# Kernel optimization log

Hardware: AMD Instinct MI355X
Metric: run time of the kernel (lower is better)

Reference implementation:

```python
"""Hybrid autoregressive decoder trunk (DEPTH layers).

Each layer (pre-RMSNorm before every sub-layer, plain residual adds):
  1. h += 1/2 * SwiGLU_1(norm(h))                        (macaron first half-step)
  2. h += W_out [ S5-SSM group | Diff-attention group ]   (parallel head groups reading one
     normalised input through ONE combined input projection; outputs concatenated)
  3. h += CrossAttn(norm(h), norm(mem))                   (4 heads into 256 memory tokens)
  4. h += 1/2 * SwiGLU_2(norm(h))                        (macaron second half-step)
final RMSNorm.

Inputs: x (BATCH, SEQ, D_MODEL), mem (BATCH, MEM_LEN, D_MODEL), per-layer parameters stacked
along a leading DEPTH axis, one T5 relative-bias table (NUM_BUCKETS, DIFF_HEADS) shared by all layers.
Output: (BATCH, SEQ, D_MODEL).
"""
import math
import jax, jax.numpy as jnp
from jax import lax


D_MODEL = 1024
BATCH = 4
SEQ = 8192
DEPTH = 2

MEM_LEN = 256
SSM_WIDTH = D_MODEL // 2
SSM_GROUP = 16
SSM_GROUPS = SSM_WIDTH // SSM_GROUP
SSM_STATE = 64
DIFF_WIDTH = D_MODEL - SSM_WIDTH
DIFF_HEADS = 4
DIFF_V_DIM = DIFF_WIDTH // DIFF_HEADS
DIFF_QK_DIM = DIFF_V_DIM // 2
MIX_WIDTH = SSM_WIDTH + DIFF_WIDTH
IN_PROJ_WIDTH = SSM_WIDTH + 3 * DIFF_WIDTH
XATTN_HEADS = 4
XATTN_HEAD_DIM = D_MODEL // XATTN_HEADS
D_FF = ((8 * D_MODEL // 3 + 127) // 128) * 128
NUM_BUCKETS = 32
MAX_DISTANCE = 128
Q_BLOCK = 128
EPS = 1e-6


def rms_norm(x, gain):
    x32 = x.astype(jnp.float32)
    y = x32 * lax.rsqrt(jnp.mean(x32 * x32, axis=-1, keepdims=True) + EPS)
    return (y * gain.astype(jnp.float32)).astype(x.dtype)


def swiglu(x, w_gate, w_up, w_down):
    return (jax.nn.silu(x @ w_gate) * (x @ w_up)) @ w_down


def rel_bucket(rel):
    """T5 unidirectional bucket of distance rel = q_pos - k_pos (negative -> bucket 0, masked later)."""
    n = jnp.maximum(rel, 0)
    max_exact = NUM_BUCKETS // 2
    n_f = jnp.maximum(n, 1).astype(jnp.float32)
    large = max_exact + (jnp.log(n_f / max_exact) / math.log(MAX_DISTANCE / max_exact)
                         * (NUM_BUCKETS - max_exact)).astype(jnp.int32)
    large = jnp.minimum(large, NUM_BUCKETS - 1)
    return jnp.where(n < max_exact, n, large)


def s5_scan(u, lam_re, lam_im, b_re, b_im, c_re, c_im, d, log_dt):
    """u: (B, L, G, H) real. Complex diagonal state (G, P) per group, ZOH discretisation.
    Returns Re(C state) + D * u, shape (B, L, G, H), float32."""
    f32 = jnp.float32
    u32 = u.astype(f32)
    lam = lax.complex(jnp.minimum(lam_re.astype(f32), -1e-4), lam_im.astype(f32))
    dt = jnp.exp(log_dt.astype(f32))[:, None]
    lam_bar = jnp.exp(lam * dt)
    b = lax.complex(b_re.astype(f32), b_im.astype(f32))
    b_bar = ((lam_bar - 1.0) / lam)[:, :, None] * b
    bu = jnp.einsum('gph,blgh->blgp', b_bar, u32.astype(jnp.complex64))
    a = jnp.broadcast_to(lam_bar, (1, u.shape[1]) + lam_bar.shape)

    def combine(e_i, e_j):
        a_i, b_i = e_i
        a_j, b_j = e_j
        return a_j * a_i, a_j * b_i + b_j

    _, states = lax.associative_scan(combine, (a, bu), axis=1)
    c = lax.complex(c_re.astype(f32), c_im.astype(f32))
    return jnp.real(jnp.einsum('ghp,blgp->blgh', c, states)) + d.astype(f32) * u32


def diff_attention(q, k, v, lam, rel_bias):
    """Causal differential attention swept over 128-query blocks.
    q, k: (B, L, H, 2, dqk); v: (B, L, H, dv); lam scalar; rel_bias (NUM_BUCKETS, H)."""
    f32 = jnp.float32
    B, L = q.shape[0], q.shape[1]
    nb = L // Q_BLOCK
    scale = DIFF_QK_DIM ** -0.5
    k32 = k.astype(f32)
    v32 = v.astype(f32)
    q_blocks = q.astype(f32).reshape(B, nb, Q_BLOCK, DIFF_HEADS, 2, DIFF_QK_DIM).transpose(1, 0, 2, 3, 4, 5)
    starts = jnp.arange(nb, dtype=jnp.int32) * Q_BLOCK
    k_pos = jnp.arange(L, dtype=jnp.int32)
    table = rel_bias.astype(f32)

    def block(args):
        qb, start = args
        rel = (start + jnp.arange(Q_BLOCK, dtype=jnp.int32))[:, None] - k_pos[None, :]
        bias = table[rel_bucket(rel)].transpose(2, 0, 1)
        s = jnp.einsum('bqhmd,bkhmd->bhmqk', qb, k32) * scale + bias[None, :, None]
        s = jnp.where(rel >= 0, s, -jnp.inf)
        p = jax.nn.softmax(s, axis=-1)
        a = p[:, :, 0] - lam * p[:, :, 1]
        return jnp.einsum('bhqk,bkhe->bqhe', a, v32)

    out = lax.map(block, (q_blocks, starts))
    return out.transpose(1, 0, 2, 3, 4).reshape(B, L, DIFF_HEADS, DIFF_V_DIM)


def hybrid_mixer(u, w_in, lam_re, lam_im, b_re, b_im, c_re, c_im, d, log_dt, w_glu, b_glu,
                 ssm_out_norm, lq1, lk1, lq2, lk2, subln, w_out, rel_bias, lam_init):
    f32 = jnp.float32
    B, L, _ = u.shape
    z = u @ w_in
    o0 = SSM_WIDTH
    ssm_in = z[..., :o0].reshape(B, L, SSM_GROUPS, SSM_GROUP)
    q = z[..., o0:o0 + DIFF_WIDTH].reshape(B, L, DIFF_HEADS, 2, DIFF_QK_DIM)
    k = z[..., o0 + DIFF_WIDTH:o0 + 2 * DIFF_WIDTH].reshape(B, L, DIFF_HEADS, 2, DIFF_QK_DIM)
    v = z[..., o0 + 2 * DIFF_WIDTH:].reshape(B, L, DIFF_HEADS, DIFF_V_DIM)

    y = s5_scan(ssm_in, lam_re, lam_im, b_re, b_im, c_re, c_im, d, log_dt).reshape(B, L, SSM_WIDTH)
    y = jax.nn.gelu(y).astype(u.dtype) @ w_glu + b_glu
    y_val, y_gate = jnp.split(y, 2, axis=-1)
    y_ssm = rms_norm(y_val * jax.nn.sigmoid(y_gate), ssm_out_norm)

    lam = (jnp.exp(jnp.sum(lq1.astype(f32) * lk1.astype(f32)))
           - jnp.exp(jnp.sum(lq2.astype(f32) * lk2.astype(f32))) + lam_init)
    o = diff_attention(q, k, v, lam, rel_bias)
    o = rms_norm(o, subln) * (1.0 - lam_init)
    y_attn = o.reshape(B, L, DIFF_WIDTH).astype(u.dtype)

    return jnp.concatenate([y_ssm.astype(u.dtype), y_attn], axis=-1) @ w_out


def memory_cross_attention(hq, m, wq, wkv, wo):
    f32 = jnp.float32
    B, L, _ = hq.shape
    q = (hq @ wq).reshape(B, L, XATTN_HEADS, XATTN_HEAD_DIM)
    kv = (m @ wkv).reshape(B, m.shape[1], 2, XATTN_HEADS, XATTN_HEAD_DIM)
    s = jnp.einsum('bqhd,bkhd->bhqk', q.astype(f32), kv[:, :, 0].astype(f32)) * XATTN_HEAD_DIM ** -0.5
    p = jax.nn.softmax(s, axis=-1)
    o = jnp.einsum('bhqk,bkhd->bqhd', p, kv[:, :, 1].astype(f32)).astype(hq.dtype)
    return o.reshape(B, L, D_MODEL) @ wo


def setup_inputs(seed: int = 0) -> dict:
    key = jax.random.key(seed)
    ks = jax.random.split(key, 40)
    f32 = jnp.float32

    def nrm(k, shape, scale):
        return jax.random.normal(k, shape, f32) * scale

    def gain(k, shape):
        return 1.0 + 0.01 * jax.random.normal(k, shape, f32)

    Lr, D, F, G, P, H = DEPTH, D_MODEL, D_FF, SSM_GROUPS, SSM_STATE, SSM_GROUP
    lam_im0 = jnp.broadcast_to(math.pi * jnp.arange(P, dtype=f32), (Lr, G, P))
    return {
        "x": nrm(ks[0], (BATCH, SEQ, D), 1.0),
        "mem": nrm(ks[1], (BATCH, MEM_LEN, D), 1.0),
        "rel_bias": nrm(ks[2], (NUM_BUCKETS, DIFF_HEADS), 0.5),
        "ffn1_norm": gain(ks[3], (Lr, D)),
        "ffn1_w_gate": nrm(ks[4], (Lr, D, F), D ** -0.5),
        "ffn1_w_up": nrm(ks[5], (Lr, D, F), D ** -0.5),
        "ffn1_w_down": nrm(ks[6], (Lr, F, D), F ** -0.5),
        "mix_norm": gain(ks[7], (Lr, D)),
        "w_in": nrm(ks[8], (Lr, D, IN_PROJ_WIDTH), D ** -0.5),
        "ssm_lambda_re": -0.5 + 0.01 * jax.random.normal(ks[9], (Lr, G, P), f32),
        "ssm_lambda_im": lam_im0 + 0.01 * jax.random.normal(ks[10], (Lr, G, P), f32),
        "ssm_b_re": nrm(ks[11], (Lr, G, P, H), (2.0 * H) ** -0.5),
        "ssm_b_im": nrm(ks[12], (Lr, G, P, H), (2.0 * H) ** -0.5),
        "ssm_c_re": nrm(ks[13], (Lr, G, H, P), (2.0 * P) ** -0.5),
        "ssm_c_im": nrm(ks[14], (Lr, G, H, P), (2.0 * P) ** -0.5),
        "ssm_d": nrm(ks[15], (Lr, G, H), 1.0),
        "ssm_log_dt": jax.random.uniform(ks[16], (Lr, G), f32, math.log(1e-3), math.log(1e-1)),
        "ssm_w_glu": nrm(ks[17], (Lr, SSM_WIDTH, 2 * SSM_WIDTH), SSM_WIDTH ** -0.5),
        "ssm_b_glu": nrm(ks[18], (Lr, 2 * SSM_WIDTH), 0.01),
        "ssm_out_norm": gain(ks[19], (Lr, SSM_WIDTH)),
        "diff_lambda_q1": nrm(ks[20], (Lr, DIFF_QK_DIM), 0.1),
        "diff_lambda_k1": nrm(ks[21], (Lr, DIFF_QK_DIM), 0.1),
        "diff_lambda_q2": nrm(ks[22], (Lr, DIFF_QK_DIM), 0.1),
        "diff_lambda_k2": nrm(ks[23], (Lr, DIFF_QK_DIM), 0.1),
        "diff_subln": gain(ks[24], (Lr, DIFF_V_DIM)),
        "w_out": nrm(ks[25], (Lr, MIX_WIDTH, D), MIX_WIDTH ** -0.5),
        "xattn_norm": gain(ks[26], (Lr, D)),
        "mem_norm": gain(ks[27], (Lr, D)),
        "xattn_wq": nrm(ks[28], (Lr, D, D), D ** -0.5),
        "xattn_wkv": nrm(ks[29], (Lr, D, 2 * D), D ** -0.5),
        "xattn_wo": nrm(ks[30], (Lr, D, D), D ** -0.5),
        "ffn2_norm": gain(ks[31], (Lr, D)),
        "ffn2_w_gate": nrm(ks[32], (Lr, D, F), D ** -0.5),
        "ffn2_w_up": nrm(ks[33], (Lr, D, F), D ** -0.5),
        "ffn2_w_down": nrm(ks[34], (Lr, F, D), F ** -0.5),
        "final_norm": gain(ks[35], (D,)),
    }


def reference(x, mem, rel_bias, ffn1_norm, ffn1_w_gate, ffn1_w_up, ffn1_w_down, mix_norm, w_in,
              ssm_lambda_re, ssm_lambda_im, ssm_b_re, ssm_b_im, ssm_c_re, ssm_c_im, ssm_d,
              ssm_log_dt, ssm_w_glu, ssm_b_glu, ssm_out_norm, diff_lambda_q1, diff_lambda_k1,
              diff_lambda_q2, diff_lambda_k2, diff_subln, w_out, xattn_norm, mem_norm, xattn_wq,
              xattn_wkv, xattn_wo, ffn2_norm, ffn2_w_gate, ffn2_w_up, ffn2_w_down, final_norm):
    h = x
    for l in range(DEPTH):
        lam_init = 0.8 - 0.6 * math.exp(-0.3 * l)
        h = h + 0.5 * swiglu(rms_norm(h, ffn1_norm[l]), ffn1_w_gate[l], ffn1_w_up[l], ffn1_w_down[l])
        h = h + hybrid_mixer(rms_norm(h, mix_norm[l]), w_in[l], ssm_lambda_re[l], ssm_lambda_im[l],
                             ssm_b_re[l], ssm_b_im[l], ssm_c_re[l], ssm_c_im[l], ssm_d[l],
                             ssm_log_dt[l], ssm_w_glu[l], ssm_b_glu[l], ssm_out_norm[l],
                             diff_lambda_q1[l], diff_lambda_k1[l], diff_lambda_q2[l],
                             diff_lambda_k2[l], diff_subln[l], w_out[l], rel_bias, lam_init)
        h = h + memory_cross_attention(rms_norm(h, xattn_norm[l]), rms_norm(mem, mem_norm[l]),
                                       xattn_wq[l], xattn_wkv[l], xattn_wo[l])
        h = h + 0.5 * swiglu(rms_norm(h, ffn2_norm[l]), ffn2_w_gate[l], ffn2_w_up[l], ffn2_w_down[l])
    return rms_norm(h, final_norm)
```

## Files before the change

kernel.hip:

```cpp
#include <hip/hip_runtime.h>
#include <hip/hip_cooperative_groups.h>
#include <cstdio>
#include <cstdint>
namespace cg = cooperative_groups;

#define LAS __attribute__((address_space(3)))
typedef unsigned short bf16_t;
typedef short bf16x8 __attribute__((ext_vector_type(8)));
typedef float f32x4 __attribute__((ext_vector_type(4)));
typedef float f32x2 __attribute__((ext_vector_type(2)));
typedef unsigned u32x4 __attribute__((ext_vector_type(4)));
typedef unsigned u32x2 __attribute__((ext_vector_type(2)));
typedef __bf16 bf16x2_t __attribute__((ext_vector_type(2)));

#ifndef PROBE
#define PROBE 0
#endif
#ifndef ATT_VAR
#define ATT_VAR 0
#endif
#ifndef DEBUG_CHECK
#define DEBUG_CHECK 0
#endif

// ... 450 lines not shown
#pragma unroll
                    for (int n = 0; n < 2; ++n)
#pragma unroll
                        for (int j = 0; j < 4; ++j) v = fmaxf(v, acc[ai][bj][m][n][j]);
                v = fq_max(v);
                const int rl = ai * 128 + wr * 64 + m * 16 + fr;
                if (fq == 0) red[rl * 4 + wc] = v;
            }
        asm volatile("s_waitcnt lgkmcnt(0)" ::: "memory"); __builtin_amdgcn_s_barrier(); asm volatile("" ::: "memory");
#pragma unroll
        for (int ai = 0; ai < 2; ++ai)
#pragma unroll
            for (int m = 0; m < 4; ++m) {
                const int rl = ai * 128 + wr * 64 + m * 16 + fr;
                const f32x4 r4 = *(const LAS f32x4*)(red + rl * 4);
                const float M = fmaxf(fmaxf(r4[0], r4[1]), fmaxf(r4[2], r4[3]));
                float s = 0.f;
#pragma unroll
                for (int bj = 0; bj < 2; ++bj)
#pragma unroll
                    for (int n = 0; n < 2; ++n)
#pragma unroll
                        for (int j = 0; j < 4; ++j) { const float p = fast_exp2(acc[ai][bj][m][n][j] - M); acc[ai][bj][m][n][j] = p; s += p; }
                s = fq_sum(s);
                if (fq == 0) red[1024 + rl * 4 + wc] = s;
            }
        asm volatile("s_waitcnt lgkmcnt(0)" ::: "memory"); __builtin_amdgcn_s_barrier(); asm volatile("" ::: "memory");
#pragma unroll
        for (int ai = 0; ai < 2; ++ai)
#pragma unroll
            for (int m = 0; m < 4; ++m) {
                const int rl = ai * 128 + wr * 64 + m * 16 + fr;
                const f32x4 r4 = *(const LAS f32x4*)(red + 1024 + rl * 4);
                const float inv = 1.f / ((r4[0] + r4[1]) + (r4[2] + r4[3]));
                const size_t row = (size_t)b * SEQ + u.pm * 256 + rl;
#pragma unroll
                for (int bj = 0; bj < 2; ++bj)
                    *(u32x4*)(P + row * D + h * 256 + bj * 128 + wc * 32 + 8 * fq) = pack8(acc[ai][bj][m][0] * inv, acc[ai][bj][m][1] * inv);
            }
    }
};
struct EpiNull {
    static constexpr bool AFTER_DRAIN = false, HAS_RS = false;
    float* sink;
    __device__ __forceinline__ void operator()(AccRef acc, const Unit& u, int wr, int wc, int fr, int fq) const {
        float t = 0.f;
#pragma unroll
        for (int ai = 0; ai < 2; ++ai)
#pragma unroll
            for (int bj = 0; bj < 2; ++bj)
#pragma unroll
                for (int m = 0; m < 4; ++m)
#pragma unroll
                    for (int n = 0; n < 2; ++n) t += acc[ai][bj][m][n][0] + acc[ai][bj][m][n][1] + acc[ai][bj][m][n][2] + acc[ai][bj][m][n][3];
        if (t == 12345.678f) sink[u.pm] = t;
    }
};
struct EpiPV {
    static constexpr bool AFTER_DRAIN = false, HAS_RS = false;
    bf16_t* O;
    __device__ __forceinline__ void operator()(AccRef acc, const Unit& u, int wr, int wc, int fr, int fq) const {
        const int b = u.bz >> 2, h = u.bz & 3;
#pragma unroll
        for (int ai = 0; ai < 2; ++ai)
#pragma unroll
            for (int m = 0; m < 4; ++m) {
                const size_t row = (size_t)b * SEQ + u.pm * 256 + ai * 128 + wr * 64 + m * 16 + fr;
#pragma unroll
                for (int bj = 0; bj < 2; ++bj)
                    *(u32x4*)(O + row * D + h * 256 + bj * 128 + wc * 32 + 8 * fq) = pack8(acc[ai][bj][m][0], acc[ai][bj][m][1]);
            }
    }
};
struct EpiSsm1 {
    static constexpr bool AFTER_DRAIN = true, HAS_RS = false;
    bf16_t* up; const float *lam_re, *lam_im, *log_dt;
    __device__ __forceinline__ void operator()(AccRef, const Unit&, int, int, int, int) const {}
    __device__ __forceinline__ void fused(AccRef acc, const Unit& u, int wr, int wc, int fr, int fq, LAS unsigned char* lds, int wid, int lane) const {
        LAS float* L = (LAS float*)lds;
#pragma unroll
        for (int ai = 0; ai < 2; ++ai)
#pragma unroll
            for (int m = 0; m < 4; ++m) {
                const int rl = ai * 128 + wr * 64 + m * 16 + fr;
#pragma unroll
                for (int n = 0; n < 2; ++n) { const int col = wc * 32 + 8 * fq + 4 * n; *(LAS f32x4*)(L + rl * 128 + (col ^ ((rl & 15) << 3))) = acc[ai][0][m][n]; }
            }
        __syncthreads();
        {
            const int g = u.bz & 31, p = lane;
            const float dtc = expf(log_dt[g]) * (float)CH;
            const float lr = fminf(lam_re[g * NP + p], -1e-4f), li = lam_im[g * NP + p];
            float sn, cs; const float mag = expf(lr * dtc); sincosf(li * dtc, &sn, &cs);
            const float ar = mag * cs, aim = mag * sn;
            const float mag32 = expf(lr * dtc * 32.f); float sn32, cs32; sincosf(li * dtc * 32.f, &sn32, &cs32);
            const float br = mag32 * cs32, bim = mag32 * sn32;
            LAS f32x2* Eb = (LAS f32x2*)(lds + LDS_RED);
            const int c0 = wid * 32;
            float xr = 0.f, xi = 0.f;
            for (int c = c0; c < c0 + 32; ++c) {
                const f32x2 l2 = *(const LAS f32x2*)(L + c * 128 + ((2 * p) ^ ((c & 15) << 3)));
                const float nr = ar * xr - aim * xi + l2[0], ni = ar * xi + aim * xr + l2[1]; xr = nr; xi = ni; }
            Eb[wid * 64 + p] = (f32x2){xr, xi};
            __syncthreads();
            xr = 0.f; xi = 0.f;
            for (int v = 0; v < wid; ++v) { const f32x2 e = Eb[v * 64 + p]; const float nr = br * xr - bim * xi + e[0], ni = br * xi + bim * xr + e[1]; xr = nr; xi = ni; }
            unsigned* dst = (unsigned*)(up + (size_t)u.bz * NCH * UPW + 512) + p;
            for (int c = c0; c < c0 + 32; ++c) {
                dst[(size_t)c * (UPW / 2)] = cvtpk(xr, xi);
                const f32x2 l2 = *(const LAS f32x2*)(L + c * 128 + ((2 * p) ^ ((c & 15) << 3)));
                const float nr = ar * xr - aim * xi + l2[0], ni = ar * xi + aim * xr + l2[1]; xr = nr; xi = ni; }
        }
        __syncthreads();
    }
};

struct GainSpec { const float* g1; const float* g2; float g2s; };
__device__ __forceinline__ float gain_of(const GainSpec& gs, int k) {
    if (!gs.g1) return 1.f;
    if (gs.g2 && k >= 512) return gs.g2[(k - 512) & 127] * gs.g2s;
    return gs.g1[k];
}
__device__ __forceinline__ void transpose_item(const float* W, int K, int N, bf16_t* WT, bool il, int nh, int hb, const GainSpec gs, LAS float* scr, int item, int lane) {
    const int nblk = N / 32, kb = item / nblk, nb = item % nblk, k0 = 64 * kb, n0 = 32 * nb;
    float tv[32];
#pragma unroll
    for (int i = 0; i < 32; ++i) { const int kk = 2 * i + (lane >> 5); tv[i] = W[(size_t)(k0 + kk) * N + n0 + (lane & 31)]; }
#pragma unroll
    for (int i = 0; i < 32; ++i) { const int kk = 2 * i + (lane >> 5); scr[kk * 33 + (lane & 31)] = tv[i] * gain_of(gs, k0 + kk); }
    asm volatile("s_waitcnt lgkmcnt(0)" ::: "memory");
    const int c = lane & 7;
#pragma unroll
    for (int j = 0; j < 4; ++j) { const int n = (lane >> 3) + 8 * j; const LAS float* s = scr + (8 * c) * 33 + n;
        u32x4 o; o.x = cvtpk(s[0 * 33], s[1 * 33]); o.y = cvtpk(s[2 * 33], s[3 * 33]); o.z = cvtpk(s[4 * 33], s[5 * 33]); o.w = cvtpk(s[6 * 33], s[7 * 33]);
        int row = n0 + n; if (il) { const int jj = row % nh, half = hb + row / nh; row = (jj >> 7) * 256 + half * 128 + (jj & 127); }
        *(u32x4*)(WT + (size_t)row * K + k0 + 8 * c) = o; }
    asm volatile("s_waitcnt lgkmcnt(0)" ::: "memory");
}

__device__ __forceinline__ void ssm_matrices(KArgsP a, int l, int g, LAS unsigned char* lds, bf16_t* Bm, bf16_t* Mt) {
    int tid = threadIdx.x; asm volatile("" : "+v"(tid));
    LAS f32x2* lamtab = (LAS f32x2*)lds;
    LAS f32x2* cc = (LAS f32x2*)(lds + 16896);
    LAS f32x2* bb = (LAS f32x2*)(lds + 16896 + 8192);
    LAS float* Kt = (LAS float*)(lds + 16896 + 16384);
    const float* lam_re = a->in[9] + (size_t)(l * NG + g) * NP; const float* lam_im = a->in[10] + (size_t)(l * NG + g) * NP;
    const float* b_re = a->in[11] + (size_t)(l * NG + g) * NP * 16; const float* b_im = a->in[12] + (size_t)(l * NG + g) * NP * 16;
    const float* c_re = a->in[13] + (size_t)(l * NG + g) * 16 * NP; const float* c_im = a->in[14] + (size_t)(l * NG + g) * 16 * NP;
    const float* dd = a->in[15] + (size_t)(l * NG + g) * 16;
    const float dt = expf(a->in[16][l * NG + g]);
    for (int idx = tid; idx < 33 * 64; idx += 512) { const int tau = idx >> 6, p = idx & 63;
        const float lr = fminf(lam_re[p], -1e-4f), li = lam_im[p]; const float zr = lr * dt * (float)tau, zi = li * dt * (float)tau;
        const float mag = expf(zr); float sn, cs; sincosf(zi, &sn, &cs); lamtab[idx] = (f32x2){mag * cs, mag * sn}; }
    for (int idx = tid; idx < 1024; idx += 512) {
        cc[idx] = (f32x2){c_re[idx], c_im[idx]};
        const int p = idx >> 4;
        const float lr = fminf(lam_re[p], -1e-4f), li = lam_im[p]; const float mag = expf(lr * dt); float sn, cs; sincosf(li * dt, &sn, &cs);
        const float ar = mag * cs - 1.f, ai = mag * sn, den = 1.f / (lr * lr + li * li);
        const float qr = (ar * lr + ai * li) * den, qi = (ai * lr - ar * li) * den;
        const float br = b_re[idx], bi = b_im[idx];
        bb[idx] = (f32x2){qr * br - qi * bi, qr * bi + qi * br};
    }
    __syncthreads();
    for (int idx = tid; idx < 32 * 256; idx += 512) { const int tau = idx >> 8, ho = (idx >> 4) & 15, hi = idx & 15; float s = 0.f;
        for (int p = 0; p < NP; ++p) { const f32x2 c = cc[ho * 64 + p], lm = lamtab[tau * 64 + p], b = bb[p * 16 + hi];
            const float wr_ = c[0] * lm[0] - c[1] * lm[1], wi_ = c[0] * lm[1] + c[1] * lm[0]; s += wr_ * b[0] - wi_ * b[1]; }
        if (tau == 0 && ho == hi) s += dd[ho];
        Kt[idx] = s; }
    __syncthreads();
    for (int ch = tid; ch < 512 * 80; ch += 512) { const int n = ch / 80, kc = ch % 80, t = n >> 4, ho = n & 15, k0 = kc * 8; float v[8];
        if (k0 < 512) { const int s = k0 >> 4, hi0 = k0 & 15;
#pragma unroll
            for (int j = 0; j < 8; ++j) v[j] = (s <= t) ? Kt[(t - s) * 256 + ho * 16 + hi0 + j] : 0.f;
        } else { const int p0 = (k0 - 512) >> 1;
#pragma unroll
            for (int j = 0; j < 4; ++j) { const f32x2 c = cc[ho * 64 + p0 + j], lm = lamtab[(t + 1) * 64 + p0 + j];
                v[2 * j] = c[0] * lm[0] - c[1] * lm[1]; v[2 * j + 1] = -(c[0] * lm[1] + c[1] * lm[0]); } }
        u32x4 o; o.x = cvtpk(v[0], v[1]); o.y = cvtpk(v[2], v[3]); o.z = cvtpk(v[4], v[5]); o.w = cvtpk(v[6], v[7]);
        *(u32x4*)(Mt + (size_t)n * UPW + k0) = o; }
    for (int ch = tid; ch < 256 * 64; ch += 512) { const int n = ch >> 6, k0 = (ch & 63) * 8; float v[8];
        if (n < 128) { const int p = n >> 1, ri = n & 1, s = k0 >> 4, hi0 = k0 & 15; const f32x2 lm = lamtab[(CH - 1 - s) * 64 + p];
#pragma unroll
            for (int j = 0; j < 8; ++j) { const f32x2 b = bb[p * 16 + hi0 + j]; v[j] = ri ? (lm[0] * b[1] + lm[1] * b[0]) : (lm[0] * b[0] - lm[1] * b[1]); }
        } else {
#pragma unroll
            for (int j = 0; j < 8; ++j) v[j] = 0.f; }
        u32x4 o; o.x = cvtpk(v[0], v[1]); o.y = cvtpk(v[2], v[3]); o.z = cvtpk(v[4], v[5]); o.w = cvtpk(v[6], v[7]);
        *(u32x4*)(Bm + (size_t)n * 512 + k0) = o; }
    __syncthreads();
}

__device__ __forceinline__ void prologue(KArgsP a, LAS unsigned char* lds, int G) {
    unsigned char* ws = a->ws;
    int tid = threadIdx.x; asm volatile("" : "+v"(tid));
    const int lane = tid & 63, wave = tid >> 6, bid = blockIdx.x;
    for (int it = bid; it < DEPTH * NG; it += G) { const int l = it >> 5, g = it & 31;
        ssm_matrices(a, l, g, lds, (bf16_t*)(ws + WS_W + l * W_LAYER + W_BM) + (size_t)g * 256 * 512, (bf16_t*)(ws + WS_W + l * W_LAYER + W_MT) + (size_t)g * 512 * UPW); }
    if (bid == 0) {
        float* sm = (float*)(ws + WS_SMALL);
        if (tid < 128) { const int l = tid >> 6, i = tid & 63;
            const float d1 = wave_sum(a->in[20][l * 64 + i] * a->in[21][l * 64 + i]), d2 = wave_sum(a->in[22][l * 64 + i] * a->in[23][l * 64 + i]);
            if (i == 0) sm[l] = expf(d1) - expf(d2) + (0.8f - 0.6f * expf(-0.3f * (float)l)); }
        for (int idx = tid; idx < 4 * 132; idx += 512) { const int h = idx / 132, n = idx % 132; int bk;
            if (n < 16) bk = n; else { const float nf = (float)n; int lg = 16 + (int)(logf(nf / 16.f) / 2.0794415416798357f * 16.f); bk = lg < 31 ? lg : 31; }
            sm[16 + idx] = a->in[2][bk * 4 + h] * LOG2E; }
    }
    { LAS float* scr = (LAS float*)(lds + wave * 16384);
      const int gw = bid * 8 + wave, NGW = G * 8;
      const int nssm = (G > DEPTH * NG) ? DEPTH * NG : 0;
      for (int it = (bid - nssm) * 8 + wave; bid >= nssm && it < DEPTH * 12288; it += (G - nssm) * 8) {
          const int l = it / 12288; int r = it % 12288; unsigned char* wl = ws + WS_W + l * W_LAYER;
          const GainSpec none{nullptr, nullptr, 0.f};
          if (r < 1408) { transpose_item(a->in[4] + (size_t)l * D * FF, D, FF, (bf16_t*)(wl + W_GU1), true, FF, 0, GainSpec{a->in[3] + l * D, nullptr, 0.f}, scr, r, lane); continue; } r -= 1408;
          if (r < 1408) { transpose_item(a->in[5] + (size_t)l * D * FF, D, FF, (bf16_t*)(wl + W_GU1), true, FF, 1, GainSpec{a->in[3] + l * D, nullptr, 0.f}, scr, r, lane); continue; } r -= 1408;
          if (r < 1408) { transpose_item(a->in[6] + (size_t)l * FF * D, FF, D, (bf16_t*)(wl + W_D1), false, 1, 0, none, scr, r, lane); continue; } r -= 1408;
          if (r < 1408) { transpose_item(a->in[32] + (size_t)l * D * FF, D, FF, (bf16_t*)(wl + W_GU2), true, FF, 0, GainSpec{a->in[31] + l * D, nullptr, 0.f}, scr, r, lane); continue; } r -= 1408;
          if (r < 1408) { transpose_item(a->in[33] + (size_t)l * D * FF, D, FF, (bf16_t*)(wl + W_GU2), true, FF, 1, GainSpec{a->in[31] + l * D, nullptr, 0.f}, scr, r, lane); continue; } r -= 1408;
          if (r < 1408) { transpose_item(a->in[34] + (size_t)l * FF * D, FF, D, (bf16_t*)(wl + W_D2), false, 1, 0, none, scr, r, lane); continue; } r -= 1408;
          if (r < 1024) { transpose_item(a->in[8] + (size_t)l * D * 2048, D, 2048, (bf16_t*)(wl + W_IN), false, 1, 0, GainSpec{a->in[7] + l * D, nullptr, 0.f}, scr, r, lane); continue; } r -= 1024;
          if (r < 256) { transpose_item(a->in[17] + (size_t)l * 512 * 1024, 512, 1024, (bf16_t*)(wl + W_GLU), true, 512, 0, none, scr, r, lane); continue; } r -= 256;
          if (r < 512) { transpose_item(a->in[25] + (size_t)l * D * D, D, D, (bf16_t*)(wl + W_OUT), false, 1, 0, GainSpec{a->in[19] + l * 512, a->in[24] + l * 128, 1.f - (0.8f - 0.6f * expf(-0.3f * (float)l))}, scr, r, lane); continue; } r -= 512;
          if (r < 512) { transpose_item(a->in[28] + (size_t)l * D * D, D, D, (bf16_t*)(wl + W_Q), false, 1, 0, GainSpec{a->in[26] + l * D, nullptr, 0.f}, scr, r, lane); continue; } r -= 512;
          if (r < 1024) { transpose_item(a->in[29] + (size_t)l * D * 2048, D, 2048, (bf16_t*)(wl + W_KV), false, 1, 0, none, scr, r, lane); continue; } r -= 1024;
          transpose_item(a->in[30] + (size_t)l * D * D, D, D, (bf16_t*)(wl + W_O), false, 1, 0, none, scr, r, lane);
      }
      for (int row = gw; row < T + DEPTH * BATCH * MEM; row += NGW) {
          const bool ismem = row >= T; const int mr = row - T, l = mr >> 10, mrow = mr & 1023;
          const float* src = ismem ? a->in[1] + (size_t)mrow * D : a->in[0] + (size_t)row * D;
          f32x4 v[4]; float s = 0.f;
#pragma unroll
          for (int j = 0; j < 4; ++j) { v[j] = *((const f32x4*)src + lane + 64 * j); s += (v[j][0] * v[j][0] + v[j][1] * v[j][1]) + (v[j][2] * v[j][2] + v[j][3] * v[j][3]); }
          s = wave_sum(s);
          if (!ismem) { if (lane < 16) ((float*)(ws + WS_SS))[(size_t)row * 16 + lane] = lane == 0 ? s : 0.f;
#pragma unroll
              for (int j = 0; j < 4; ++j) *((u32x2*)(ws + WS_HB + (size_t)row * D * 2) + lane + 64 * j) = (u32x2){cvtpk(v[j][0], v[j][1]), cvtpk(v[j][2], v[j][3])};
          } else { const float rs = rsqrtf(s * (1.f / D) + EPS); const float* gn = a->in[27] + l * D;
#pragma unroll
              for (int j = 0; j < 4; ++j) { const f32x4 gg = *((const f32x4*)gn + lane + 64 * j);
                  *((u32x2*)(ws + WS_MEMN + ((size_t)l * 1024 + mrow) * D * 2) + lane + 64 * j) = (u32x2){cvtpk(v[j][0] * rs * gg[0], v[j][1] * rs * gg[1]), cvtpk(v[j][2] * rs * gg[2], v[j][3] * rs * gg[3])}; }
          }
      }
    }
}

constexpr int AT_KROW = 256, AT_VROW = 128, AT_KBUF = 64 * AT_KROW, AT_VBUF = 128 * AT_VROW;
constexpr int AT_NBUF = 3, AT_K0 = 0, AT_V0 = AT_NBUF * AT_KBUF, AT_BIAS = AT_V0 + AT_NBUF * AT_VBUF;

__device__ __forceinline__ void at_tile(LAS unsigned char* Kb, LAS unsigned char* Vb, const LAS float* biasl, int r, int g, int k0, int qw0, int qrow, float cfar,
                                        const bf16x8 (&qf)[2][2], float (&mrow)[2], f32x4 (&ol)[2], f32x4 (&o)[2][8], bool first) {
    f32x4 s[2][4];
    const bool far = (qw0 - (k0 + 63)) >= 128;
    const float cf = far ? cfar : 0.f;
    const float ci0 = first ? cf : cf - mrow[0], ci1 = first ? cf : cf - mrow[1];
    bf16x8 kfa[8], kfb[8];
#pragma unroll
    for (int kb = 0; kb < 4; ++kb)
#pragma unroll
        for (int ks = 0; ks < 2; ++ks) kfa[kb * 2 + ks] = *(const LAS bf16x8*)(Kb + (kb * 16 + r) * AT_KROW + (((ks * 4 + g) ^ r) * 16));
    __builtin_amdgcn_sched_barrier(0);
#pragma unroll
    for (int kb = 0; kb < 4; ++kb)
#pragma unroll
        for (int ks = 0; ks < 2; ++ks) kfb[kb * 2 + ks] = *(const LAS bf16x8*)(Kb + (kb * 16 + r) * AT_KROW + (((8 + ks * 4 + g) ^ r) * 16));
    __builtin_amdgcn_sched_barrier(0);
#pragma unroll
    for (int kb = 0; kb < 4; ++kb) s[0][kb] = __builtin_amdgcn_mfma_f32_16x16x32_bf16(kfa[kb * 2], qf[0][0], (f32x4){ci0, ci0, ci0, ci0}, 0, 0, 0);
#pragma unroll
    for (int kb = 0; kb < 4; ++kb) s[0][kb] = __builtin_amdgcn_mfma_f32_16x16x32_bf16(kfa[kb * 2 + 1], qf[0][1], s[0][kb], 0, 0, 0);
    __builtin_amdgcn_sched_barrier(0);
    bf16x8 vf[16];
#pragma unroll
    for (int db = 0; db < 4; ++db)
#pragma unroll
        for (int kk = 0; kk < 2; ++kk) vf[db * 2 + kk] = *(const LAS bf16x8*)(Vb + (db * 16 + r) * AT_VROW + (((kk * 4 + g) ^ (r >> 1)) * 16));
    __builtin_amdgcn_sched_barrier(0);
#pragma unroll
    for (int kb = 0; kb < 4; ++kb) s[1][kb] = __builtin_amdgcn_mfma_f32_16x16x32_bf16(kfb[kb * 2], qf[1][0], (f32x4){ci1, ci1, ci1, ci1}, 0, 0, 0);
#pragma unroll
    for (int kb = 0; kb < 4; ++kb) s[1][kb] = __builtin_amdgcn_mfma_f32_16x16x32_bf16(kfb[kb * 2 + 1], qf[1][1], s[1][kb], 0, 0, 0);
    __builtin_amdgcn_sched_barrier(0);
    if (!far) {
        float badd[4][4];
#pragma unroll
        for (int kb = 0; kb < 4; ++kb)
#pragma unroll
            for (int j = 0; j < 4; ++j) { const int key = k0 + (kb >> 1) * 32 + g * 8 + (kb & 1) * 4 + j, dist = qrow - key;
                const int idx = dist < 0 ? 0 : (dist > 128 ? 128 : dist);
                badd[kb][j] = biasl[idx]; }
#pragma unroll
        for (int kb = 0; kb < 4; ++kb)
#pragma unroll
            for (int j = 0; j < 4; ++j) { const int key = k0 + (kb >> 1) * 32 + g * 8 + (kb & 1) * 4 + j;
                const float ad = (qrow >= key) ? badd[kb][j] : -INFINITY;
                s[0][kb][j] += ad; s[1][kb][j] += ad; }
    }
    float mx[2];
#pragma unroll
    for (int m = 0; m < 2; ++m) {
        float v = max3f(s[m][0][0], s[m][0][1], s[m][0][2]);
        v = max3f(v, s[m][0][3], s[m][1][0]); v = max3f(v, s[m][1][1], s[m][1][2]); v = max3f(v, s[m][1][3], s[m][2][0]);
        v = max3f(v, s[m][2][1], s[m][2][2]); v = max3f(v, s[m][2][3], s[m][3][0]); v = max3f(v, s[m][3][1], s[m][3][2]); v = max2f(v, s[m][3][3]);
        mx[m] = xl_max(v);
    }
    if (first || __any(max2f(mx[0], mx[1]) > 6.0f)) {
#pragma unroll
        for (int m = 0; m < 2; ++m) {
            const float delta = first ? mx[m] : fmaxf(mx[m], 0.f), alpha = first ? 0.f : fast_exp2(-delta);
            mrow[m] = first ? delta : mrow[m] + delta;
            ol[m] = ol[m] * alpha;
#pragma unroll
            for (int db = 0; db < 8; ++db) o[m][db] = o[m][db] * alpha;
#pragma unroll
            for (int kb = 0; kb < 4; ++kb) s[m][kb] = s[m][kb] - delta;
        }
    }
#pragma unroll
    for (int kb = 0; kb < 4; ++kb)
#pragma unroll
        for (int j = 0; j < 4; ++j) s[0][kb][j] = fast_exp2(s[0][kb][j]);
    bf16x8 pf0[2], pf1[2];
#pragma unroll
    for (int kk = 0; kk < 2; ++kk) { const u32x4 pw = pack8(s[0][2 * kk], s[0][2 * kk + 1]); pf0[kk] = __builtin_bit_cast(bf16x8, pw); }
    __builtin_amdgcn_sched_barrier(0);
#pragma unroll
    for (int db = 4; db < 8; ++db)
#pragma unroll
        for (int kk = 0; kk < 2; ++kk) vf[db * 2 + kk] = *(const LAS bf16x8*)(Vb + (db * 16 + r) * AT_VROW + (((kk * 4 + g) ^ (r >> 1)) * 16));
    __builtin_amdgcn_sched_barrier(0);
#pragma unroll
    for (int i = 0; i < 16; ++i) {
        const int db = i >> 1, kk = i & 1;
        o[0][db] = __builtin_amdgcn_mfma_f32_16x16x32_bf16(vf[db * 2 + kk], pf0[kk], o[0][db], 0, 0, 0);
        s[1][i >> 2][i & 3] = fast_exp2(s[1][i >> 2][i & 3]);
        __builtin_amdgcn_sched_barrier(0);
    }
    const short one = (short)0x3F80; const bf16x8 ones = {one, one, one, one, one, one, one, one};
    ol[0] = __builtin_amdgcn_mfma_f32_16x16x32_bf16(ones, pf0[0], ol[0], 0, 0, 0);
    ol[0] = __builtin_amdgcn_mfma_f32_16x16x32_bf16(ones, pf0[1], ol[0], 0, 0, 0);
#pragma unroll
    for (int kk = 0; kk < 2; ++kk) { const u32x4 pw = pack8(s[1][2 * kk], s[1][2 * kk + 1]); pf1[kk] = __builtin_bit_cast(bf16x8, pw); }
    __builtin_amdgcn_sched_barrier(0);
#pragma unroll
    for (int kk = 0; kk < 2; ++kk)
#pragma unroll
        for (int db = 0; db < 8; ++db) o[1][db] = __builtin_amdgcn_mfma_f32_16x16x32_bf16(vf[db * 2 + kk], pf1[kk], o[1][db], 0, 0, 0);
    ol[1] = __builtin_amdgcn_mfma_f32_16x16x32_bf16(ones, pf1[0], ol[1], 0, 0, 0);
    ol[1] = __builtin_amdgcn_mfma_f32_16x16x32_bf16(ones, pf1[1], ol[1], 0, 0, 0);
    __builtin_amdgcn_sched_barrier(0);
}

__device__ __forceinline__ void attn_qblock(int b, int h, int q0, float lam, LAS unsigned char* lds, const bf16_t* qbuf, const bf16_t* kbuf, const bf16_t* vT, bf16_t* mix, const float* bias_g, const float* ssm_sq, bool var) {
    int tid = threadIdx.x; asm volatile("" : "+v"(tid));
    const int lane = tid & 63, w = __builtin_amdgcn_readfirstlane(tid >> 6), r = lane & 15, g = lane >> 4;
    const int qw0 = q0 + w * 16, qrow = qw0 + r;
    LAS float* biasl = (LAS float*)(lds + AT_BIAS);
    __syncthreads();
    if (tid < 129) biasl[tid] = bias_g[h * 132 + tid];
    bf16x8 qf[2][2];
    { const bf16_t* qp = qbuf + ((size_t)(b * SEQ + qrow)) * 512 + h * 128 + g * 8;
#pragma unroll
      for (int m = 0; m < 2; ++m)
#pragma unroll
          for (int ks = 0; ks < 2; ++ks) qf[m][ks] = *(const bf16x8*)(qp + m * 64 + ks * 32); }
    f32x4 o[2][8];
#pragma unroll
    for (int m = 0; m < 2; ++m)
#pragma unroll
        for (int db = 0; db < 8; ++db) o[m][db] = (f32x4){0.f, 0.f, 0.f, 0.f};
    float mrow[2] = {0.f, 0.f};
    f32x4 ol[2] = {(f32x4){0.f, 0.f, 0.f, 0.f}, (f32x4){0.f, 0.f, 0.f, 0.f}};
    const int ntiles = (q0 + 128) >> 6;
    unsigned gk[2], lk[2], gv[2], lv[2];
#pragma unroll
    for (int i = 0; i < 2; ++i) { const int c = tid + i * 512;
        { const int key = c >> 4, ch = c & 15, rho = ((key >> 5) * 2 + ((key >> 2) & 1)) * 16 + ((key >> 3) & 3) * 4 + (key & 3); gk[i] = key * 512 + ch * 8; lk[i] = rho * AT_KROW + ((ch ^ (rho & 15)) * 16); }
        { const int dv = c >> 3, ch = c & 7; gv[i] = dv * SEQ + ch * 8; lv[i] = dv * AT_VROW + ((ch ^ ((dv >> 1) & 7)) * 16); } }
    const bf16_t* kbase = kbuf + ((size_t)b * SEQ) * 512 + h * 128;
    const bf16_t* vbase = vT + ((size_t)(b * 4 + h) * 128) * SEQ;
    u32x4 kreg[2], vreg[2];
#pragma unroll
    for (int i = 0; i < 2; ++i) { kreg[i] = *(const u32x4*)(kbase + gk[i]); vreg[i] = *(const u32x4*)(vbase + gv[i]); }
#pragma unroll
    for (int i = 0; i < 2; ++i) { *(LAS u32x4*)(lds + AT_K0 + lk[i]) = kreg[i]; *(LAS u32x4*)(lds + AT_V0 + lv[i]) = vreg[i]; }
    __syncthreads();
    const float cfar = biasl[128];
    int cur = 0;
    for (int kt = 0; kt < ntiles; ++kt) {
        const int k0 = kt * 64, nxt = (cur == AT_NBUF - 1) ? 0 : cur + 1;
        const bool pf = (kt + 1 < ntiles);
        if (pf) {
#pragma unroll
            for (int i = 0; i < 2; ++i) { kreg[i] = *(const u32x4*)(kbase + (size_t)(k0 + 64) * 512 + gk[i]); vreg[i] = *(const u32x4*)(vbase + (k0 + 64) + gv[i]); } }
        if (k0 <= qw0 + 15) at_tile(lds + AT_K0 + cur * AT_KBUF, lds + AT_V0 + cur * AT_VBUF, biasl, r, g, k0, qw0, qrow, cfar, qf, mrow, ol, o, kt == 0);
        if (pf) {
#pragma unroll
            for (int i = 0; i < 2; ++i) { *(LAS u32x4*)(lds + AT_K0 + nxt * AT_KBUF + lk[i]) = kreg[i]; *(LAS u32x4*)(lds + AT_V0 + nxt * AT_VBUF + lv[i]) = vreg[i]; } }
        __syncthreads();
        cur = nxt;
    }
    const float inv0 = 1.f / ol[0][0], inv1 = lam / ol[1][0];
    float ssq = 0.f;
#pragma unroll
    for (int db = 0; db < 8; ++db)
#pragma unroll
        for (int j = 0; j < 4; ++j) { const float v = o[0][db][j] * inv0 - o[1][db][j] * inv1; o[0][db][j] = v; ssq += v * v; }
    ssq = fq_sum(ssq);
    const float rn = rsqrtf(ssq * (1.f / 128.f) + EPS) * sqrtf(ss_sum16(ssm_sq, b * SEQ + qrow) * (1.f / 512.f) + EPS);
    bf16_t* op = mix + ((size_t)(b * SEQ + qrow)) * D + 512 + h * 128 + g * 4;
#pragma unroll
    for (int db = 0; db < 8; ++db) *(u32x2*)(op + db * 16) = (u32x2){cvtpk(o[0][db][0] * rn, o[0][db][1] * rn), cvtpk(o[0][db][2] * rn, o[0][db][3] * rn)};
}

#if DEBUG_CHECK
__device__ __forceinline__ unsigned hash_u(unsigned x) { x ^= x >> 16; x *= 0x7feb352dU; x ^= x >> 15; x *= 0x846ca68bU; x ^= x >> 16; return x; }
__device__ __forceinline__ void dbg_flag(unsigned* ctl, int id, float got, float ref, float rtol, float atol) {
    const float d = fabsf(got - ref);
    if (!(d <= atol + rtol * fabsf(ref))) atomicAdd(ctl + 64 + id, 1u);
}
#endif

__global__ void __launch_bounds__(512, 2) fwd_kernel(Args a) {
    extern __shared__ __attribute__((aligned(16))) unsigned char lds_raw[];
    LAS unsigned char* lds = (LAS unsigned char*)lds_raw;
    cg::grid_group grid = cg::this_grid();
    const int G = gridDim.x;
#define PH KArgsP ka = KARGS(); int bid = blockIdx.x, G = gridDim.x, tidl = threadIdx.x; asm volatile("" : "+s"(bid), "+s"(G), "+v"(tidl)); const int lane = tidl & 63, wave = tidl >> 6; (void)lane; (void)wave; unsigned char* ws = ka->ws; float* ssb = (float*)(ws + WS_SS); float* ssm_ss = (float*)(ws + WS_SSM_SS); const float* smalls = (const float*)(ws + WS_SMALL); \
    bf16_t* hb = (bf16_t*)(ws + WS_HB); unsigned char* ar = ws + WS_AR; unsigned char* wl = ws + WS_W + l * W_LAYER; float* hbuf = ka->out; \
    (void)ssb; (void)ssm_ss; (void)smalls; (void)hb; (void)ar; (void)wl; (void)hbuf;
    if (threadIdx.x < 2) ((LAS unsigned*)(lds + LDS_XB))[threadIdx.x] = 0u;
    __syncthreads();
    (void)xcd_barrier_post((unsigned*)(KARGS()->ws + WS_CTL) + 1024, (volatile LAS unsigned*)(lds + LDS_XB));
    for (int rep = 0; rep < (PROBE == 5 ? 2 : 1); ++rep) prologue(KARGS(), lds, G);
    grid.sync();
#define GSYNC() do { XcdBarrier xb_; xb_.bar = (unsigned*)(KARGS()->ws + WS_CTL) + 1024; xb_.x = xb_xcc_id(); xb_.st = (volatile LAS unsigned*)(lds + LDS_XB); xcd_barrier(xb_); } while (0)

    for (int l = 0; l < DEPTH; ++l) {
        if (PROBE == 4) { for (int rep = 0; rep < 10; ++rep) GSYNC(); }
        for (int rep = 0; rep < (PROBE == 2 ? 2 : 1); ++rep)
        { PH StdSched S; S.init(T, 2 * FF, G, bid, D, D); EpiFfnUp E{(bf16_t*)(ar + AR_HID), ssb + (size_t)(4 * l + 0) * T * 16, (const LAS float*)(lds + LDS_RS)};
          gemm_phase<EpiFfnUp, StdSched, true>(lds, hb, (const bf16_t*)(wl + W_GU1), D, D, D, S, E); }
        GSYNC();
        if (PROBE == 6) { PH StdSched S; S.init(T, D, G, bid, FF, FF); EpiNull E{(float*)(ws + WS_CTL + 20000)};
          gemm_phase<EpiNull, StdSched, false>(lds, (const bf16_t*)(ar + AR_HID), (const bf16_t*)(wl + W_D1), FF, FF, FF, S, E); }
        for (int rep = (PROBE == 7 ? 0 : 1); rep < 2; ++rep)
        { PH StdSched S; S.init(T, D, G, bid, FF, FF); EpiResid E{hb, ssb + (size_t)(4 * l + 1) * T * 16, (PROBE == 7 && rep == 0) ? 0.f : 0.5f, nullptr, nullptr};
          gemm_phase<EpiResid, StdSched, true>(lds, (const bf16_t*)(ar + AR_HID), (const bf16_t*)(wl + W_D1), FF, FF, FF, S, E); }
        GSYNC();
        for (int rep = 0; rep < (PROBE == 3 ? 2 : 1); ++rep)
        { PH StdSched S; S.init(T, 2048, G, bid, D, D); EpiWin E{ar, ssb + (size_t)(4 * l + 1) * T * 16, (const LAS float*)(lds + LDS_RS)};
          gemm_phase<EpiWin, StdSched, true>(lds, hb, (const bf16_t*)(wl + W_IN), D, D, D, S, E); }
        GSYNC();
        for (int rep = 0; rep < (PROBE == 3 ? 2 : 1); ++rep)
        if ((int)blockIdx.x < 128) { PH Ssm1Sched S{bid}; EpiSsm1 E{(bf16_t*)(ar + AR_UP), ka->in[9] + (size_t)l * NG * NP, ka->in[10] + (size_t)l * NG * NP, ka->in[16] + (size_t)l * NG};
          gemm_phase<EpiSsm1, Ssm1Sched, false>(lds, (const bf16_t*)(ar + AR_UP), (const bf16_t*)(wl + W_BM), UPW, 512, 512, S, E); }
        else if (l == 0) { PH WkvSched S{G, bid}; EpiWkv E{(bf16_t*)(ws + WS_KX), (bf16_t*)(ws + WS_VXT)};
          gemm_phase<EpiWkv, WkvSched, false>(lds, (const bf16_t*)(ws + WS_MEMN), (const bf16_t*)(ws + WS_W + W_KV), D, D, D, S, E); }
        GSYNC();
        for (int rep = 0; rep < (PROBE == 3 ? 2 : 1); ++rep)
        { PH Ssm2Sched S{G, bid}; EpiSsm2 E{(bf16_t*)(ar + AR_Y)};
          gemm_phase<EpiSsm2, Ssm2Sched, false>(lds, (const bf16_t*)(ar + AR_UP), (const bf16_t*)(wl + W_MT), UPW, UPW, UPW, S, E); }
        GSYNC();
        for (int rep = 0; rep < (PROBE == 8 ? 2 : 1); ++rep)
        { PH StdSched S; S.init(T, 1024, G, bid, 512, 512); EpiGlu E{(bf16_t*)(ar + AR_MIX), ka->in[18] + (size_t)l * 1024, ssm_ss + (size_t)l * T * 16};
          gemm_phase<EpiGlu, StdSched, true>(lds, (const bf16_t*)(ar + AR_Y), (const bf16_t*)(wl + W_GLU), 512, 512, 512, S, E); }
        GSYNC();
        { PH const float lam = smalls[l];
          for (int rep = 0; rep < ((PROBE == 1 || ATT_VAR) ? 2 : 1); ++rep)
          for (int uidx = bid; uidx < 512; uidx += G) { const bool var = ATT_VAR && rep == 0;
              int bh = uidx >> 5, j = uidx & 31;
              if (G == 256) { bh = (bid & 7) + 8 * (uidx >> 8); j = bid >> 3; }
              const int b = bh >> 2, h = bh & 3;
              attn_qblock(b, h, j * 128, lam, lds, (const bf16_t*)(ar + AR_Q), (const bf16_t*)(ar + AR_K), (const bf16_t*)(ar + AR_VT), (bf16_t*)(ar + AR_MIX), smalls + 16, ssm_ss + (size_t)l * T * 16, var);
              attn_qblock(b, h, (63 - j) * 128, lam, lds, (const bf16_t*)(ar + AR_Q), (const bf16_t*)(ar + AR_K), (const bf16_t*)(ar + AR_VT), (bf16_t*)(ar + AR_MIX), smalls + 16, ssm_ss + (size_t)l * T * 16, var); }
        }
        GSYNC();
        for (int rep = (PROBE == 7 ? 0 : 1); rep < 2; ++rep)
        { PH StdSched S; S.init(T, D, G, bid, D, D); EpiResidT<true> E{hb, ssb + (size_t)(4 * l + 2) * T * 16, (PROBE == 7 && rep == 0) ? 0.f : 1.f, ssm_ss + (size_t)l * T * 16, (const LAS float*)(lds + LDS_RS)};
          gemm_phase<EpiResidT<true>, StdSched, true>(lds, (const bf16_t*)(ar + AR_MIX), (const bf16_t*)(wl + W_OUT), D, D, D, S, E); }
        GSYNC();
        for (int rep = 0; rep < (PROBE == 3 ? 2 : 1); ++rep)
        { PH StdSched S; S.init(T, D, G, bid, D, D); EpiWq E{(bf16_t*)(ar + AR_QX), ssb + (size_t)(4 * l + 2) * T * 16, 0.0625f * LOG2E, (const LAS float*)(lds + LDS_RS)};
          gemm_phase<EpiWq, StdSched, true>(lds, hb, (const bf16_t*)(wl + W_Q), D, D, D, S, E); }
        GSYNC();
        for (int rep = 0; rep < (PROBE == 3 ? 2 : 1); ++rep)
        { PH XaSched S{G, bid, (unsigned)MEM * 1024, 256u}; EpiSoftmax E{(bf16_t*)(ar + AR_P), (LAS float*)(lds + LDS_RED)};
          gemm_phase<EpiSoftmax, XaSched, true>(lds, (const bf16_t*)(ar + AR_QX), (const bf16_t*)(ws + WS_KX) + (size_t)l * 1024 * 1024, D, D, 256, S, E); }
        GSYNC();
        for (int rep = 0; rep < (PROBE == 3 ? 2 : 1); ++rep)
        { PH XaSched S{G, bid, 4u * 65536u, 65536u}; EpiPV E{(bf16_t*)(ar + AR_OX)};
          gemm_phase<EpiPV, XaSched, false>(lds, (const bf16_t*)(ar + AR_P), (const bf16_t*)(ws + WS_VXT) + (size_t)l * 1024 * 1024, D, 256, 256, S, E); }
        GSYNC();
        for (int rep = (PROBE == 7 ? 0 : 1); rep < 2; ++rep)
        { PH StdSched S; S.init(T, D, G, bid, D, D); EpiResid E{hb, ssb + (size_t)(4 * l + 3) * T * 16, (PROBE == 7 && rep == 0) ? 0.f : 1.f, nullptr, nullptr};
          gemm_phase<EpiResid, StdSched, true>(lds, (const bf16_t*)(ar + AR_OX), (const bf16_t*)(wl + W_O), D, D, D, S, E); }
        GSYNC();
        for (int rep = 0; rep < (PROBE == 2 ? 2 : 1); ++rep)
        { PH StdSched S; S.init(T, 2 * FF, G, bid, D, D); EpiFfnUp E{(bf16_t*)(ar + AR_HID), ssb + (size_t)(4 * l + 3) * T * 16, (const LAS float*)(lds + LDS_RS)};
          gemm_phase<EpiFfnUp, StdSched, true>(lds, hb, (const bf16_t*)(wl + W_GU2), D, D, D, S, E); }
        GSYNC();
        if (PROBE == 6) { PH StdSched S; S.init(T, D, G, bid, FF, FF); EpiNull E{(float*)(ws + WS_CTL + 20000)};
          gemm_phase<EpiNull, StdSched, false>(lds, (const bf16_t*)(ar + AR_HID), (const bf16_t*)(wl + W_D2), FF, FF, FF, S, E); }
        for (int rep = (PROBE == 7 ? 0 : 1); rep < 2; ++rep)
        { PH StdSched S; S.init(T, D, G, bid, FF, FF); EpiResid E{hb, ssb + (size_t)(4 * l + 4) * T * 16, (PROBE == 7 && rep == 0) ? 0.f : 0.5f, nullptr, nullptr};
          gemm_phase<EpiResid, StdSched, true>(lds, (const bf16_t*)(ar + AR_HID), (const bf16_t*)(wl + W_D2), FF, FF, FF, S, E); }
        GSYNC();
    }
    { const int l = 0; PH const float* sq = ssb + (size_t)8 * T * 16; const float* gn = ka->in[35];
      for (int row = bid * 8 + wave; row < T; row += G * 8) { const float rs = rsqrtf(ss_sum16(sq, row) * (1.f / D) + EPS);
#pragma unroll
          for (int j = 0; j < 2; ++j) { const u32x4 w = *((const u32x4*)(hb + (size_t)row * D) + lane + 64 * j);
              const f32x4 g0 = *((const f32x4*)gn + 2 * (lane + 64 * j)), g1 = *((const f32x4*)gn + 2 * (lane + 64 * j) + 1);
              f32x4 v0, v1;
              v0[0] = __uint_as_float(w.x << 16) * rs * g0[0]; v0[1] = __uint_as_float(w.x & 0xffff0000u) * rs * g0[1]; v0[2] = __uint_as_float(w.y << 16) * rs * g0[2]; v0[3] = __uint_as_float(w.y & 0xffff0000u) * rs * g0[3];
              v1[0] = __uint_as_float(w.z << 16) * rs * g1[0]; v1[1] = __uint_as_float(w.z & 0xffff0000u) * rs * g1[1]; v1[2] = __uint_as_float(w.w << 16) * rs * g1[2]; v1[3] = __uint_as_float(w.w & 0xffff0000u) * rs * g1[3];
              f32x4* op = (f32x4*)(hbuf + (size_t)row * D) + 2 * (lane + 64 * j); op[0] = v0; op[1] = v1; } } }
}

extern "C" void kernel_launch(void* const* d_in, const int* in_sizes, int n_in, void* d_out, int out_size, void* d_ws, size_t ws_size, hipStream_t stream) {
    static int grid = 0;
    if (grid == 0) {
        if (n_in != 36 || out_size != T * D || ws_size < WS_END) { fprintf(stderr, "kernel_launch: unexpected problem (n_in %d out %d ws %zu)\n", n_in, out_size, ws_size); grid = -1; return; }
        int dev = 0, cus = 0, per_cu = 0;
        if (hipGetDevice(&dev) != hipSuccess || hipDeviceGetAttribute(&cus, hipDeviceAttributeMultiprocessorCount, dev) != hipSuccess) { grid = -1; return; }
        if (hipFuncSetAttribute((const void*)fwd_kernel, hipFuncAttributeMaxDynamicSharedMemorySize, LDS_BYTES) != hipSuccess) { fprintf(stderr, "hipFuncSetAttribute failed\n"); grid = -1; return; }
        if (hipOccupancyMaxActiveBlocksPerMultiprocessor(&per_cu, (const void*)fwd_kernel, 512, LDS_BYTES) != hipSuccess || per_cu < 1) { fprintf(stderr, "occupancy query: %d\n", per_cu); }
        (void)hipGetLastError();
        grid = cus;
        if (grid != 256) fprintf(stderr, "kernel_launch: %d CUs (expected 256)\n", grid);
    }
    if (grid < 0) return;
    (void)hipMemsetAsync((char*)d_ws + WS_CTL, 0, 32768, stream);
    Args a{};
    for (int i = 0; i < 36; ++i) a.in[i] = (const float*)d_in[i];
    a.out = (float*)d_out; a.ws = (unsigned char*)d_ws;
    void* args[] = {&a};
    hipError_t e = hipLaunchCooperativeKernel((const void*)fwd_kernel, dim3(grid), dim3(512), args, LDS_BYTES, stream);
    if (e != hipSuccess) fprintf(stderr, "cooperative launch failed: %s (grid %d)\n", hipGetErrorString(e), grid);
}
```

Measured before the change: 4.337 ms.

## Stage attention K/V tiles with direct global-to-LDS loads and hoist V fragment reads

Replaces the register-staged K/V prefetch (global load into VGPRs, then an LDS store after the tile compute) with global_load_lds direct-to-LDS copies. The swizzled LDS layout is reproduced by inverting the address mapping on the global side, and the loop waits on vmcnt before each barrier. It also moves the second half of the V fragment LDS reads ahead of the rescale branch so they overlap with softmax work. This saves VGPRs and LDS write instructions, but relies on the per-lane global address remapping being correct and on the ordering the explicit waitcnt enforces.

```diff
diff --git a/kernel.hip b/kernel.hip
--- a/kernel.hip
+++ b/kernel.hip
@@ -776,6 +776,11 @@
         v = max3f(v, s[m][2][1], s[m][2][2]); v = max3f(v, s[m][2][3], s[m][3][0]); v = max3f(v, s[m][3][1], s[m][3][2]); v = max2f(v, s[m][3][3]);
         mx[m] = xl_max(v);
     }
+#pragma unroll
+    for (int db = 4; db < 8; ++db)
+#pragma unroll
+        for (int kk = 0; kk < 2; ++kk) vf[db * 2 + kk] = *(const LAS bf16x8*)(Vb + (db * 16 + r) * AT_VROW + (((kk * 4 + g) ^ (r >> 1)) * 16));
+    __builtin_amdgcn_sched_barrier(0);
     if (first || __any(max2f(mx[0], mx[1]) > 6.0f)) {
 #pragma unroll
         for (int m = 0; m < 2; ++m) {
@@ -795,11 +800,6 @@
     bf16x8 pf0[2], pf1[2];
 #pragma unroll
     for (int kk = 0; kk < 2; ++kk) { const u32x4 pw = pack8(s[0][2 * kk], s[0][2 * kk + 1]); pf0[kk] = __builtin_bit_cast(bf16x8, pw); }
-    __builtin_amdgcn_sched_barrier(0);
-#pragma unroll
-    for (int db = 4; db < 8; ++db)
-#pragma unroll
-        for (int kk = 0; kk < 2; ++kk) vf[db * 2 + kk] = *(const LAS bf16x8*)(Vb + (db * 16 + r) * AT_VROW + (((kk * 4 + g) ^ (r >> 1)) * 16));
     __builtin_amdgcn_sched_barrier(0);
 #pragma unroll
     for (int i = 0; i < 16; ++i) {
@@ -844,34 +844,30 @@
     float mrow[2] = {0.f, 0.f};
     f32x4 ol[2] = {(f32x4){0.f, 0.f, 0.f, 0.f}, (f32x4){0.f, 0.f, 0.f, 0.f}};
     const int ntiles = (q0 + 128) >> 6;
-    unsigned gk[2], lk[2], gv[2], lv[2];
-#pragma unroll
-    for (int i = 0; i < 2; ++i) { const int c = tid + i * 512;
-        { const int key = c >> 4, ch = c & 15, rho = ((key >> 5) * 2 + ((key >> 2) & 1)) * 16 + ((key >> 3) & 3) * 4 + (key & 3); gk[i] = key * 512 + ch * 8; lk[i] = rho * AT_KROW + ((ch ^ (rho & 15)) * 16); }
-        { const int dv = c >> 3, ch = c & 7; gv[i] = dv * SEQ + ch * 8; lv[i] = dv * AT_VROW + ((ch ^ ((dv >> 1) & 7)) * 16); } }
-    const bf16_t* kbase = kbuf + ((size_t)b * SEQ) * 512 + h * 128;
-    const bf16_t* vbase = vT + ((size_t)(b * 4 + h) * 128) * SEQ;
-    u32x4 kreg[2], vreg[2];
-#pragma unroll
-    for (int i = 0; i < 2; ++i) { kreg[i] = *(const u32x4*)(kbase + gk[i]); vreg[i] = *(const u32x4*)(vbase + gv[i]); }
-#pragma unroll
-    for (int i = 0; i < 2; ++i) { *(LAS u32x4*)(lds + AT_K0 + lk[i]) = kreg[i]; *(LAS u32x4*)(lds + AT_V0 + lv[i]) = vreg[i]; }
+    unsigned gk[2], gv[2];
+#pragma unroll
+    for (int i = 0; i < 2; ++i) { const int c = w + 8 * i;
+        { const int rho = 4 * c + (lane >> 4), ph = lane & 15, ch = ph ^ (rho & 15), kb = rho >> 4, key = (kb >> 1) * 32 + ((rho >> 2) & 3) * 8 + (kb & 1) * 4 + (rho & 3); gk[i] = (unsigned)(key * 512 + ch * 8) * 2u; }
+        { const int dv = 8 * c + (lane >> 3), ph = lane & 7, ch = ph ^ ((dv >> 1) & 7); gv[i] = (unsigned)(dv * SEQ + ch * 8) * 2u; } }
+    const char* kbase = (const char*)(kbuf + ((size_t)b * SEQ) * 512 + h * 128);
+    const char* vbase = (const char*)(vT + ((size_t)(b * 4 + h) * 128) * SEQ);
+#define AT_STAGE(buf, k0_) do { _Pragma("unroll") for (int _i = 0; _i < 2; ++_i) { \
+        __builtin_amdgcn_global_load_lds((const unsigned*)(kbase + (size_t)(k0_) * 1024 + gk[_i]), (LAS unsigned*)(lds + AT_K0 + (buf) * AT_KBUF + (w + 8 * _i) * 1024), 16, 0, 0); \
+        __builtin_amdgcn_global_load_lds((const unsigned*)(vbase + (size_t)(k0_) * 2 + gv[_i]), (LAS unsigned*)(lds + AT_V0 + (buf) * AT_VBUF + (w + 8 * _i) * 1024), 16, 0, 0); } } while (0)
+    AT_STAGE(0, 0);
+    asm volatile("s_waitcnt vmcnt(0)" ::: "memory");
     __syncthreads();
     const float cfar = biasl[128];
     int cur = 0;
     for (int kt = 0; kt < ntiles; ++kt) {
         const int k0 = kt * 64, nxt = (cur == AT_NBUF - 1) ? 0 : cur + 1;
-        const bool pf = (kt + 1 < ntiles);
-        if (pf) {
-#pragma unroll
-            for (int i = 0; i < 2; ++i) { kreg[i] = *(const u32x4*)(kbase + (size_t)(k0 + 64) * 512 + gk[i]); vreg[i] = *(const u32x4*)(vbase + (k0 + 64) + gv[i]); } }
+        if (kt + 1 < ntiles) AT_STAGE(nxt, k0 + 64);
         if (k0 <= qw0 + 15) at_tile(lds + AT_K0 + cur * AT_KBUF, lds + AT_V0 + cur * AT_VBUF, biasl, r, g, k0, qw0, qrow, cfar, qf, mrow, ol, o, kt == 0);
-        if (pf) {
-#pragma unroll
-            for (int i = 0; i < 2; ++i) { *(LAS u32x4*)(lds + AT_K0 + nxt * AT_KBUF + lk[i]) = kreg[i]; *(LAS u32x4*)(lds + AT_V0 + nxt * AT_VBUF + lv[i]) = vreg[i]; } }
+        asm volatile("s_waitcnt vmcnt(0)" ::: "memory");
         __syncthreads();
         cur = nxt;
     }
+#undef AT_STAGE
     const float inv0 = 1.f / ol[0][0], inv1 = lam / ol[1][0];
     float ssq = 0.f;
 #pragma unroll
```

Result: no change. 4.319 ms (-0.4%).
